# Optimization experiments

Hardware: AMD Instinct MI355X
Metric: run time of the kernel (lower is better)

Reference implementation:

```python
"""Hybrid bidirectional encoder trunk (Hymba-style parallel head groups).

Each layer:
  h   = RMSNorm_pre(x)
  p   = h @ w_in                      # single combined input projection, columns split among groups
  yc  = short gated conv mixer on p[..., :3*D_CONV]   (8 heads x 64 channels)
  yf  = Re(2-D DFT over (positions, 64 group channels)) on p[..., 3*D_CONV:]  (8 channel groups x 64)
  m   = concat(HeadRMSNorm(yc), HeadRMSNorm(yf)) @ w_out
  x   = x + RMSNorm_post(m)
  f   = relu(RMSNorm_pre2(x) @ w_up)^2 @ w_down
  x   = x + RMSNorm_post2(f)

Inputs:  x_prompt (BATCH, SEQ, D_MODEL), x_sample (DEC_BATCH, DEC_SEQ, D_MODEL), per-layer weights stacked on a leading DEPTH axis.
Outputs: (y_prompt (BATCH, SEQ, D_MODEL), y_sample (DEC_BATCH, DEC_SEQ, D_MODEL)).
"""
import jax, jax.numpy as jnp
from jax import lax

D_MODEL = 1024
BATCH = 2
SEQ = 16384
DEPTH = 4
DEC_BATCH = 8
DEC_SEQ = 8192

D_MIX = D_MODEL
HEAD_DIM = 64
D_CONV = D_MIX // 2
D_FOURIER = D_MIX - D_CONV
N_CONV_HEADS = D_CONV // HEAD_DIM
N_FOURIER_GROUPS = D_FOURIER // HEAD_DIM
CONV_WIDTH = 3
D_FF = 4 * D_MODEL
D_IN_PROJ = 3 * D_CONV + D_FOURIER
EPS = 1e-6


def rms_norm(x, g):
    xf = x.astype(jnp.float32)
    y = xf * lax.rsqrt(jnp.mean(xf * xf, axis=-1, keepdims=True) + EPS)
    return (y * g.astype(jnp.float32)).astype(x.dtype)


def head_rms_norm(u, g, n_heads):
    b, s, d = u.shape
    uf = u.astype(jnp.float32).reshape(b, s, n_heads, d // n_heads)
    uf = uf * lax.rsqrt(jnp.mean(uf * uf, axis=-1, keepdims=True) + EPS)
    return (uf.reshape(b, s, d) * g.astype(jnp.float32)).astype(u.dtype)


def short_conv_mixer(u, conv_w):
    gate_b, gate_c, v = jnp.split(u, 3, axis=-1)
    z = gate_c * v
    zp = jnp.pad(z, ((0, 0), (1, 1), (0, 0)))
    conv = zp[:, :-2] * conv_w[0] + zp[:, 1:-1] * conv_w[1] + zp[:, 2:] * conv_w[2]
    return gate_b * conv


def fourier_mixer(u):
    b, s, d = u.shape
    ug = u.astype(jnp.float32).reshape(b, s, N_FOURIER_GROUPS, HEAD_DIM)
    yg = jnp.fft.fftn(ug, axes=(1, 3), norm="ortho").real
    return yg.reshape(b, s, d).astype(u.dtype)


def encoder_layer(x, g_mix_pre, w_in, conv_w, g_conv_out, g_fourier_out, w_out,
                  g_mix_post, g_mlp_pre, w_up, w_down, g_mlp_post):
    h = rms_norm(x, g_mix_pre)
    p = jnp.einsum("bsd,de->bse", h, w_in)
    yc = short_conv_mixer(p[..., :3 * D_CONV], conv_w)
    yf = fourier_mixer(p[..., 3 * D_CONV:])
    merged = jnp.concatenate(
        [head_rms_norm(yc, g_conv_out, N_CONV_HEADS),
         head_rms_norm(yf, g_fourier_out, N_FOURIER_GROUPS)], axis=-1)
    m = jnp.einsum("bse,ed->bsd", merged, w_out)
    x = x + rms_norm(m, g_mix_post)
    h2 = rms_norm(x, g_mlp_pre)
    a = jax.nn.relu(jnp.einsum("bsd,df->bsf", h2, w_up))
    f = jnp.einsum("bsf,fd->bsd", a * a, w_down)
    return x + rms_norm(f, g_mlp_post)


def run_trunk(x, g_mix_pre, w_in, conv_w, g_conv_out, g_fourier_out, w_out,
              g_mix_post, g_mlp_pre, w_up, w_down, g_mlp_post):
    for l in range(DEPTH):
        x = encoder_layer(x, g_mix_pre[l], w_in[l], conv_w[l], g_conv_out[l],
                          g_fourier_out[l], w_out[l], g_mix_post[l], g_mlp_pre[l],
                          w_up[l], w_down[l], g_mlp_post[l])
    return x


def setup_inputs(seed: int = 0) -> dict:
    key = jax.random.key(seed)
    ks = jax.random.split(key, 13)
    f32 = jnp.float32

    def gain(k, d):
        return 1.0 + 0.05 * jax.random.normal(k, (DEPTH, d), f32)

    return {
        "x_prompt": jax.random.normal(ks[0], (BATCH, SEQ, D_MODEL), f32),
        "x_sample": jax.random.normal(ks[1], (DEC_BATCH, DEC_SEQ, D_MODEL), f32),
        "g_mix_pre": gain(ks[2], D_MODEL),
        "w_in": jax.random.normal(ks[3], (DEPTH, D_MODEL, D_IN_PROJ), f32) * D_MODEL ** -0.5,
        "conv_w": jax.random.normal(ks[4], (DEPTH, CONV_WIDTH, D_CONV), f32) * CONV_WIDTH ** -0.5,
        "g_conv_out": gain(ks[5], D_CONV),
        "g_fourier_out": gain(ks[6], D_FOURIER),
        "w_out": jax.random.normal(ks[7], (DEPTH, D_MIX, D_MODEL), f32) * D_MIX ** -0.5,
        "g_mix_post": gain(ks[8], D_MODEL),
        "g_mlp_pre": gain(ks[9], D_MODEL),
        "w_up": jax.random.normal(ks[10], (DEPTH, D_MODEL, D_FF), f32) * D_MODEL ** -0.5,
        "w_down": jax.random.normal(ks[11], (DEPTH, D_FF, D_MODEL), f32) * D_FF ** -0.5,
        "g_mlp_post": gain(ks[12], D_MODEL),
    }


def reference(x_prompt, x_sample, g_mix_pre, w_in, conv_w, g_conv_out, g_fourier_out,
              w_out, g_mix_post, g_mlp_pre, w_up, w_down, g_mlp_post):
    y_prompt = run_trunk(x_prompt, g_mix_pre, w_in, conv_w, g_conv_out, g_fourier_out,
                         w_out, g_mix_post, g_mlp_pre, w_up, w_down, g_mlp_post)
    y_sample = run_trunk(x_sample, g_mix_pre, w_in, conv_w, g_conv_out, g_fourier_out,
                         w_out, g_mix_post, g_mlp_pre, w_up, w_down, g_mlp_post)
    return (y_prompt, y_sample)
```

## Files before the change

### kernel.hip

```cpp
#include <hip/hip_runtime.h>
#include <hip/hip_cooperative_groups.h>
#include <cstdio>
namespace cg = cooperative_groups;

#define LAS __attribute__((address_space(3)))
typedef unsigned short bf16_t;
typedef short bf16x8 __attribute__((ext_vector_type(8)));
typedef float f32x4 __attribute__((ext_vector_type(4)));
typedef float f32x2 __attribute__((ext_vector_type(2)));
typedef unsigned u32x4 __attribute__((ext_vector_type(4)));
typedef unsigned u32x2 __attribute__((ext_vector_type(2)));

constexpr int D = 1024, DIN = 2048, DFF = 4096, NL = 4;
constexpr int SP = 16384, BP = 2, SS = 8192, BS = 8;
constexpr int TP = BP * SP, TS = BS * SS, T = TP + TS;
constexpr float EPS = 1e-6f;
constexpr int NCH = 2;
constexpr int TCH = T / NCH;

constexpr size_t MiB = (size_t)1 << 20;
constexpr size_t WS_W = 1 * MiB;
constexpr size_t WL_IN = 0, WL_OUT = 4 * MiB, WL_UP = 6 * MiB, WL_DN = 14 * MiB, WL_SZ = 22 * MiB;
constexpr size_t WS_X = WS_W + NL * WL_SZ;
constexpr size_t WS_H = WS_X + (size_t)T * D * 2;
constexpr size_t WS_INTER = WS_H + (size_t)T * D * 2;
constexpr size_t WS_MF = WS_INTER + (size_t)T * 256 * 8;
constexpr size_t WS_RS = WS_MF + (size_t)T * D * 2;
constexpr size_t WS_END = WS_RS + 1 * MiB;

constexpr int LDS_STAGE = 131072, LDS_MISC = 139264, LDS_BYTES = LDS_MISC + 4096;
constexpr int NTHREADS = 512, NWAVES = 8;

struct Params {
    const float* xp; const float* xs; const float* g_mix_pre; const float* w_in; const float* conv_w;
    const float* g_conv_out; const float* g_fourier_out; const float* w_out; const float* g_mix_post;
    const float* g_mlp_pre; const float* w_up; const float* w_down; const float* g_mlp_post;
    float* out; unsigned char* ws;
};

__device__ __forceinline__ unsigned cvt_pk_bf16(float lo, float hi) { unsigned r; asm volatile("v_cvt_pk_bf16_f32 %0, %1, %2" : "=v"(r) : "v"(lo), "v"(hi)); return r; }
__device__ __forceinline__ float bf_lo(unsigned w) { return __uint_as_float(w << 16); }
__device__ __forceinline__ float bf_hi(unsigned w) { return __uint_as_float(w & 0xffff0000u); }
__device__ __forceinline__ float wave_sum(float v) {
#pragma unroll
    for (int o = 1; o < 64; o <<= 1) v += __shfl_xor(v, o);
    return v;
}
__device__ __forceinline__ void load8(const bf16_t* ptr, float (&v)[8]) {
    const u32x4 q = *(const u32x4*)ptr;
    v[0] = bf_lo(q.x); v[1] = bf_hi(q.x); v[2] = bf_lo(q.y); v[3] = bf_hi(q.y); v[4] = bf_lo(q.z); v[5] = bf_hi(q.z); v[6] = bf_lo(q.w); v[7] = bf_hi(q.w);
}

namespace pg8 {
constexpr int BM = 256, BK = 64, HALF = 128, HTB = HALF * BK * 2, STAGE_BYTES = 8 * HTB, NXCD = 8, WGM = 8;
__device__ __forceinline__ int lds_byte(int r, int c) { const int st = (r >> 4) * 2 + (c >> 5), rr = r & 15, cc = c & 31, ob = rr * 64 + cc * 2; return st * 1024 + (ob ^ (((ob >> 9) & 1) << 5)); }
__device__ __forceinline__ void stage_rc(int b, int& R, int& C) { const int st = b / 1024, sb = b % 1024, swz = sb ^ (((sb >> 9) & 1) << 5); R = (st >> 1) * 16 + swz / 64; C = (st & 1) * 32 + (swz % 64) / 2; }
__device__ __forceinline__ int perm32(int rho) { const int n = rho >> 4, i = rho & 15; return 8 * (i >> 2) + 4 * n + (i & 3); }

struct Unit { int pm, pn; };
struct Gemm { const bf16_t* A; const bf16_t* Bt; int M, N, K; };

struct StaticOrder {
    int nM, nN, nwg, G, c;
    __device__ void init(int M, int N, int G_, int c_) { nM = M / BM; nN = N / BM; nwg = nM * nN; G = G_; c = c_; }
    __device__ bool next(int i, Unit& u) const {
        const long L = (long)i * G + c; if (L >= nwg) return false;
        int wgid = (int)L; { const int q = nwg / NXCD, r = nwg % NXCD, xcd = wgid % NXCD, off = wgid / NXCD; wgid = (xcd < r ? xcd * (q + 1) : r * (q + 1) + (xcd - r) * q) + off; }
        const int nig = WGM * nN, gid = wgid / nig, fm = gid * WGM, gsz = (nM - fm) < WGM ? (nM - fm) : WGM;
        u.pm = fm + ((wgid % nig) % gsz); u.pn = (wgid % nig) / gsz; return true;
    }
};

struct EpiBf16 {
    bf16_t* O; int ldc; int act; const float* rs;
    __device__ __forceinline__ void operator()(const f32x4 (&acc)[2][2][4][2], const Unit& u, int wr, int wc, int fr, int fq) const {
        const int row0 = u.pm * BM + wr * 64 + fr; const int col0 = u.pn * BM + wc * 32 + 8 * fq;
#pragma unroll
        for (int ai = 0; ai < 2; ++ai)
#pragma unroll
            for (int m = 0; m < 4; ++m) { bf16_t* rowp = O + (size_t)(row0 + ai * HALF + m * 16) * ldc + col0; const float sc = rs ? rs[row0 + ai * HALF + m * 16] : 1.f;
#pragma unroll
                for (int bj = 0; bj < 2; ++bj) { f32x4 v0 = acc[ai][bj][m][0] * sc, v1 = acc[ai][bj][m][1] * sc;
                    if (act) {
#pragma unroll
                        for (int j = 0; j < 4; ++j) { const float a0 = fmaxf(v0[j], 0.f), a1 = fmaxf(v1[j], 0.f); v0[j] = a0 * a0; v1[j] = a1 * a1; } }
                    u32x4 w; w.x = cvt_pk_bf16(v0[0], v0[1]); w.y = cvt_pk_bf16(v0[2], v0[3]); w.z = cvt_pk_bf16(v1[0], v1[1]); w.w = cvt_pk_bf16(v1[2], v1[3]);
                    *(u32x4*)(rowp + bj * HALF) = w; } }
    }
};

template <class Epi, class Sched>
__device__ __forceinline__ void gemm_phase(LAS unsigned char* lds, const Gemm g, const Sched& S, const Epi& E) {
    int tid_ = threadIdx.x; asm volatile("" : "+v"(tid_));
    const int tid = tid_, wid = __builtin_amdgcn_readfirstlane(tid >> 6), lane = tid & 63, wr = wid >> 2, wc = wid & 3, fr = lane & 15, fq = lane >> 4;
    const int K = g.K, nt = K / BK;
    unsigned voffA[2], voffB[2];
#pragma unroll
    for (int i = 0; i < 2; ++i) { int R, C; stage_rc(tid * 16 + i * 8192, R, C); const int Rb = (R & ~31) + perm32(R & 31);
        voffA[i] = (unsigned)(R * K + C) * 2u; voffB[i] = (unsigned)(Rb * K + C) * 2u; }
    const size_t kstep = (size_t)(BK * 2);
    const size_t hstep = (size_t)HALF * K * 2;
    const size_t tstep = 2 * hstep;
    const unsigned ldsw = (unsigned)wid * 1024u;
    const int aoff = lds_byte(wr * 64 + fr, fq * 8), boff = lds_byte(wc * 32 + fr, fq * 8);
#define PG8_SA(b, h) (((b) * 2 + (h)) * HTB)
#define PG8_SB(b, h) ((4 + (b) * 2 + (h)) * HTB)
#define PG8_STAGE(bufoff, gbase, voff) do { _Pragma("unroll") for (int _i = 0; _i < 2; ++_i) \
        __builtin_amdgcn_global_load_lds((const unsigned*)((const char*)(gbase) + (voff)[_i]), (LAS unsigned*)(lds + (bufoff) + ldsw + _i * 8192), 16, 0, 0); } while (0)
#define PG8_LDA(dst, b, h) do { _Pragma("unroll") for (int m = 0; m < 4; ++m) _Pragma("unroll") for (int k = 0; k < 2; ++k) dst[m][k] = *(const LAS bf16x8*)(lds + PG8_SA(b, h) + aoff + m * 2048 + k * 1024); } while (0)
#define PG8_LDB(dst, b, h) do { _Pragma("unroll") for (int n = 0; n < 2; ++n) _Pragma("unroll") for (int k = 0; k < 2; ++k) dst[n][k] = *(const LAS bf16x8*)(lds + PG8_SB(b, h) + boff + n * 2048 + k * 1024); } while (0)
#define PG8_MMA(ai, bj, At, Bt) do { __builtin_amdgcn_s_setprio(1); _Pragma("unroll") for (int m = 0; m < 4; ++m) _Pragma("unroll") for (int n = 0; n < 2; ++n) _Pragma("unroll") for (int k = 0; k < 2; ++k) \
        acc[ai][bj][m][n] = __builtin_amdgcn_mfma_f32_16x16x32_bf16(Bt[n][k], At[m][k], acc[ai][bj][m][n], 0, 0, 0); __builtin_amdgcn_s_setprio(0); } while (0)
#define PG8_WAIT_V(n) asm volatile("s_waitcnt vmcnt(" #n ")" ::: "memory")
#define PG8_WAIT_L(n) asm volatile("s_waitcnt lgkmcnt(" #n ")" ::: "memory")
#define PG8_BAR __builtin_amdgcn_s_barrier()
#define PG8_SCHED __builtin_amdgcn_sched_barrier(0)
    Unit cur, nxt; int ui = 0;
    if (!S.next(0, cur)) return;
    f32x4 acc[2][2][4][2];
#pragma unroll
    for (int a = 0; a < 2; ++a)
#pragma unroll
        for (int b = 0; b < 2; ++b)
#pragma unroll
            for (int m = 0; m < 4; ++m)
#pragma unroll
                for (int n = 0; n < 2; ++n) acc[a][b][m][n] = (f32x4){0.f, 0.f, 0.f, 0.f};
    bf16x8 At[4][2], B0[2][2], B1[2][2];
    const char* cA = (const char*)g.A + (size_t)cur.pm * tstep; const char* cB = (const char*)g.Bt + (size_t)cur.pn * tstep;
    PG8_STAGE(PG8_SB(0, 0), cB, voffB); PG8_STAGE(PG8_SA(0, 0), cA, voffA); PG8_STAGE(PG8_SB(0, 1), cB + hstep, voffB); PG8_STAGE(PG8_SA(0, 1), cA + hstep, voffA);
    if (wr == 1) PG8_BAR;
    PG8_WAIT_V(4); PG8_BAR;
    PG8_STAGE(PG8_SB(1, 0), cB + kstep, voffB); PG8_STAGE(PG8_SA(1, 0), cA + kstep, voffA); PG8_STAGE(PG8_SB(1, 1), cB + hstep + kstep, voffB);
    PG8_WAIT_V(6); PG8_BAR;
    for (;;) {
        const bool has_next = S.next(ui + 1, nxt);
        const char* nA = has_next ? (const char*)g.A + (size_t)nxt.pm * tstep : cA; const char* nB = has_next ? (const char*)g.Bt + (size_t)nxt.pn * tstep : cB;
        for (int t = 0; t < nt; t += 2) {
            const bool last = (t == nt - 2);
            const char* a1 = cA + (size_t)(t + 1) * kstep;
            const char* a2 = last ? nA : cA + (size_t)(t + 2) * kstep; const char* b2 = last ? nB : cB + (size_t)(t + 2) * kstep;
            const char* a3 = a2 + kstep; const char* b3 = b2 + kstep;
            PG8_LDB(B0, 0, 0); PG8_SCHED; PG8_LDA(At, 0, 0); PG8_STAGE(PG8_SA(1, 1), a1 + hstep, voffA);
            PG8_WAIT_L(8); PG8_BAR; PG8_WAIT_L(0); PG8_MMA(0, 0, At, B0); PG8_BAR; PG8_SCHED;
            PG8_LDB(B1, 0, 1); PG8_STAGE(PG8_SB(0, 0), b2, voffB);
            PG8_BAR; PG8_WAIT_L(0); PG8_MMA(0, 1, At, B1); PG8_BAR;
            PG8_LDA(At, 0, 1); PG8_STAGE(PG8_SA(0, 0), a2, voffA);
            PG8_BAR; PG8_WAIT_L(0); PG8_MMA(1, 0, At, B0); PG8_BAR; PG8_SCHED;
            PG8_STAGE(PG8_SB(0, 1), b2 + hstep, voffB);
            PG8_WAIT_V(6); PG8_BAR; PG8_MMA(1, 1, At, B1); PG8_BAR;
            PG8_LDB(B0, 1, 0); PG8_SCHED; PG8_LDA(At, 1, 0); PG8_STAGE(PG8_SA(0, 1), a2 + hstep, voffA);
            PG8_WAIT_L(8); PG8_BAR; PG8_WAIT_L(0); PG8_MMA(0, 0, At, B0); PG8_BAR; PG8_SCHED;
            PG8_LDB(B1, 1, 1); PG8_STAGE(PG8_SB(1, 0), b3, voffB);
            PG8_BAR; PG8_WAIT_L(0); PG8_MMA(0, 1, At, B1); PG8_BAR;
            PG8_LDA(At, 1, 1); PG8_STAGE(PG8_SA(1, 0), a3, voffA);
            PG8_BAR; PG8_WAIT_L(0); PG8_MMA(1, 0, At, B0); PG8_BAR; PG8_SCHED;
            PG8_STAGE(PG8_SB(1, 1), b3 + hstep, voffB);
            PG8_WAIT_V(6); PG8_BAR; PG8_MMA(1, 1, At, B1); PG8_BAR;
        }
        E(acc, cur, wr, wc, fr, fq);
        if (!has_next) break;
#pragma unroll
        for (int a = 0; a < 2; ++a)
#pragma unroll
            for (int b = 0; b < 2; ++b)
#pragma unroll
                for (int m = 0; m < 4; ++m)
#pragma unroll
                    for (int n = 0; n < 2; ++n) acc[a][b][m][n] = (f32x4){0.f, 0.f, 0.f, 0.f};
        cur = nxt; cA = nA; cB = nB; ++ui;
    }
    PG8_WAIT_V(0);
    if (wr == 0) PG8_BAR;
    PG8_BAR;
#undef PG8_SA
#undef PG8_SB
#undef PG8_STAGE
#undef PG8_LDA
#undef PG8_LDB
#undef PG8_MMA
#undef PG8_WAIT_V
#undef PG8_WAIT_L
#undef PG8_BAR
#undef PG8_SCHED
}
}

__device__ __forceinline__ void p0_transpose_item(const float* W, int K, int ldN, int nblk, bf16_t* WT, const float* gain, LAS float* scr, int item, int lane) {
    const int kb = item / nblk, nb = item % nblk, k0 = 64 * kb, n0 = 32 * nb;
#pragma unroll 8
    for (int i = 0; i < 32; ++i) { const int kk = 2 * i + (lane >> 5); const float gk = gain ? gain[k0 + kk] : 1.f;
        scr[kk * 33 + (lane & 31)] = W[(size_t)(k0 + kk) * ldN + n0 + (lane & 31)] * gk; }
    asm volatile("s_waitcnt lgkmcnt(0)" ::: "memory");
    const int c = lane & 7;
#pragma unroll
    for (int j = 0; j < 4; ++j) { const int n = (lane >> 3) + 8 * j; const LAS float* s = scr + (8 * c) * 33 + n;
        u32x4 o; o.x = cvt_pk_bf16(s[0 * 33], s[1 * 33]); o.y = cvt_pk_bf16(s[2 * 33], s[3 * 33]); o.z = cvt_pk_bf16(s[4 * 33], s[5 * 33]); o.w = cvt_pk_bf16(s[6 * 33], s[7 * 33]);
        *(u32x4*)(WT + (size_t)(n0 + n) * K + k0 + 8 * c) = o; }
    asm volatile("s_waitcnt lgkmcnt(0)" ::: "memory");
}
__device__ __forceinline__ void p0_fold_item(const float* Win  , const float* gpre, bf16_t* WT  , const LAS float* tab, int item, int lane) {
    const int kb = item >> 3, g = item & 7, k = kb * 64 + lane;
    const float gk = gpre[k] * 0.125f;
    const f32x4* src = (const f32x4*)(Win + (size_t)k * DIN + 1536 + g * 64);
    float row[64];
#pragma unroll
    for (int i = 0; i < 16; ++i) { const f32x4 v = src[i]; row[4 * i] = v.x * gk; row[4 * i + 1] = v.y * gk; row[4 * i + 2] = v.z * gk; row[4 * i + 3] = v.w * gk; }
    for (int j = 0; j < 64; ++j) {
        const int cj = (j == 0) ? 0 : (j == 1 ? 32 : (j >> 1)), off = (j >= 2 && (j & 1)) ? 16 : 0;
        float acc = 0.f;
#pragma unroll
        for (int d = 0; d < 64; ++d) acc += row[d] * tab[(cj * d + off) & 63];
        WT[(size_t)(1536 + g * 64 + j) * D + k] = (bf16_t)(cvt_pk_bf16(acc, 0.f) & 0xffffu);
    }
}
__device__ __forceinline__ void x_row_init(const float* xrow, bf16_t* orow, float* rs, int lane) {
    const f32x4* xr = (const f32x4*)xrow + lane;
    f32x4 v[4]; float s = 0.f;
#pragma unroll
    for (int j = 0; j < 4; ++j) { v[j] = xr[64 * j]; s += (v[j].x * v[j].x + v[j].y * v[j].y) + (v[j].z * v[j].z + v[j].w * v[j].w); }
    const float rstd = rsqrtf(wave_sum(s) * (1.f / D) + EPS);
    u32x2* o8 = (u32x2*)orow + lane;
#pragma unroll
    for (int j = 0; j < 4; ++j) { u32x2 w; w.x = cvt_pk_bf16(v[j].x, v[j].y); w.y = cvt_pk_bf16(v[j].z, v[j].w); o8[64 * j] = w; }
    if (lane == 0) *rs = rstd;
}

template <int NR>
__device__ __forceinline__ void row_pass_rows(bf16_t* X, const bf16_t* MF, const float* gain, float* rs, float* outf, int t0, int lane) {
    u32x4 xa[NR][2], ma[NR][2];
#pragma unroll
    for (int r = 0; r < NR; ++r) { const u32x4* xr = (const u32x4*)(X + (size_t)(t0 + r) * D); const u32x4* mr = (const u32x4*)(MF + (size_t)(t0 + r) * D);
        xa[r][0] = xr[lane]; xa[r][1] = xr[64 + lane]; ma[r][0] = mr[lane]; ma[r][1] = mr[64 + lane]; }
    float g[16];
    { const f32x4* g0 = (const f32x4*)(gain + lane * 8); const f32x4* g1 = (const f32x4*)(gain + 512 + lane * 8);
#pragma unroll
      for (int h = 0; h < 2; ++h) { const f32x4 a = g0[h], b = g1[h];
#pragma unroll
        for (int k = 0; k < 4; ++k) { g[4 * h + k] = a[k]; g[8 + 4 * h + k] = b[k]; } } }
#pragma unroll
    for (int r = 0; r < NR; ++r) {
        float x[16], m[16];
#pragma unroll
        for (int h = 0; h < 2; ++h) { const u32x4 xq = xa[r][h], mq = ma[r][h];
            x[8 * h + 0] = bf_lo(xq.x); x[8 * h + 1] = bf_hi(xq.x); x[8 * h + 2] = bf_lo(xq.y); x[8 * h + 3] = bf_hi(xq.y); x[8 * h + 4] = bf_lo(xq.z); x[8 * h + 5] = bf_hi(xq.z); x[8 * h + 6] = bf_lo(xq.w); x[8 * h + 7] = bf_hi(xq.w);
            m[8 * h + 0] = bf_lo(mq.x); m[8 * h + 1] = bf_hi(mq.x); m[8 * h + 2] = bf_lo(mq.y); m[8 * h + 3] = bf_hi(mq.y); m[8 * h + 4] = bf_lo(mq.z); m[8 * h + 5] = bf_hi(mq.z); m[8 * h + 6] = bf_lo(mq.w); m[8 * h + 7] = bf_hi(mq.w); }
        float sm = 0.f;
#pragma unroll
        for (int k = 0; k < 16; ++k) sm += m[k] * m[k];
        const float rm = rsqrtf(wave_sum(sm) * (1.f / D) + EPS);
        float s1 = 0.f;
#pragma unroll
        for (int k = 0; k < 16; ++k) { x[k] = x[k] + m[k] * rm * g[k]; s1 += x[k] * x[k]; }
        if (outf) {
            f32x4* o = (f32x4*)(outf + (size_t)(t0 + r) * D);
            o[lane * 2] = (f32x4){x[0], x[1], x[2], x[3]}; o[lane * 2 + 1] = (f32x4){x[4], x[5], x[6], x[7]};
            o[128 + lane * 2] = (f32x4){x[8], x[9], x[10], x[11]}; o[128 + lane * 2 + 1] = (f32x4){x[12], x[13], x[14], x[15]};
        } else {
            const float r1 = rsqrtf(wave_sum(s1) * (1.f / D) + EPS);
            u32x4* xo = (u32x4*)(X + (size_t)(t0 + r) * D);
            u32x4 w0, w1;
            w0.x = cvt_pk_bf16(x[0], x[1]); w0.y = cvt_pk_bf16(x[2], x[3]); w0.z = cvt_pk_bf16(x[4], x[5]); w0.w = cvt_pk_bf16(x[6], x[7]);
            w1.x = cvt_pk_bf16(x[8], x[9]); w1.y = cvt_pk_bf16(x[10], x[11]); w1.z = cvt_pk_bf16(x[12], x[13]); w1.w = cvt_pk_bf16(x[14], x[15]);
            xo[lane] = w0; xo[64 + lane] = w1;
            if (lane == 0) rs[t0 + r] = r1;
        }
    }
}

__device__ __forceinline__ void conv_wave_item(const bf16_t* p, const float* cw, bf16_t* Hm, int t0, int pos0, int S, int lane) {
    float w0[8], w1[8], w2[8];
    { const f32x4* a = (const f32x4*)(cw + lane * 8); const f32x4* b = (const f32x4*)(cw + 512 + lane * 8); const f32x4* c = (const f32x4*)(cw + 1024 + lane * 8);
#pragma unroll
      for (int h = 0; h < 2; ++h) { const f32x4 va = a[h], vb = b[h], vc = c[h];
#pragma unroll
        for (int k = 0; k < 4; ++k) { w0[4 * h + k] = va[k]; w1[4 * h + k] = vb[k]; w2[4 * h + k] = vc[k]; } } }
    float zp[8], zc[8], zn[8], ga[8], gb[8];
    const bf16_t* base = p + (size_t)t0 * DIN + lane * 8;
    if (pos0 == 0) {
#pragma unroll
        for (int k = 0; k < 8; ++k) zp[k] = 0.f;
    } else { load8(base - DIN + 512, ga); load8(base - DIN + 1024, gb);
#pragma unroll
        for (int k = 0; k < 8; ++k) zp[k] = ga[k] * gb[k]; }
    load8(base + 512, ga); load8(base + 1024, gb);
#pragma unroll
    for (int k = 0; k < 8; ++k) zc[k] = ga[k] * gb[k];
#pragma unroll 4
    for (int i = 0; i < 16; ++i) {
        const bf16_t* r = base + (size_t)i * DIN;
        if (pos0 + i + 1 == S) {
#pragma unroll
            for (int k = 0; k < 8; ++k) zn[k] = 0.f;
        } else { load8(r + DIN + 512, ga); load8(r + DIN + 1024, gb);
#pragma unroll
            for (int k = 0; k < 8; ++k) zn[k] = ga[k] * gb[k]; }
        load8(r, gb);
        float y[8], ss = 0.f;
#pragma unroll
        for (int k = 0; k < 8; ++k) { y[k] = gb[k] * (zp[k] * w0[k] + zc[k] * w1[k] + zn[k] * w2[k]); ss += y[k] * y[k]; }
        ss += __shfl_xor(ss, 1); ss += __shfl_xor(ss, 2); ss += __shfl_xor(ss, 4);
        const float rs = rsqrtf(ss * (1.f / 64.f) + EPS);
        u32x4 o; o.x = cvt_pk_bf16(y[0] * rs, y[1] * rs); o.y = cvt_pk_bf16(y[2] * rs, y[3] * rs); o.z = cvt_pk_bf16(y[4] * rs, y[5] * rs); o.w = cvt_pk_bf16(y[6] * rs, y[7] * rs);
        *(u32x4*)(Hm + (size_t)(t0 + i) * D + lane * 8) = o;
#pragma unroll
        for (int k = 0; k < 8; ++k) { zp[k] = zc[k]; zc[k] = zn[k]; }
    }
}

constexpr int XSTR = 272;
constexpr int RSTR = 34;
constexpr int LDS_XT = 0, LDS_R = 36864, LDS_OST = 106496;
#define LBAR() do { asm volatile("s_waitcnt lgkmcnt(0)" ::: "memory"); __builtin_amdgcn_s_barrier(); asm volatile("" ::: "memory"); } while (0)
__device__ __forceinline__ int seq_base(int bs) { return bs < BP ? bs * SP : TP + (bs - BP) * SS; }

__device__ __forceinline__ void dft_frags(bf16x8 (&Br)[4], bf16x8 (&Bi)[4], int log2n, int kt, int lane) {
    const int N = 1 << log2n, k = 16 * kt + (lane & 15); const float sc = 2.f / (float)N;
#pragma unroll
    for (int ks = 0; ks < 4; ++ks) { u32x4 wr, wi;
#pragma unroll
        for (int e2 = 0; e2 < 4; ++e2) { float c0, s0, c1, s1; const int n0 = 32 * ks + 8 * (lane >> 4) + 2 * e2;
            sincospif(-(float)((n0 * k) & (N - 1)) * sc, &s0, &c0); sincospif(-(float)(((n0 + 1) * k) & (N - 1)) * sc, &s1, &c1);
            wr[e2] = cvt_pk_bf16(c0, c1); wi[e2] = cvt_pk_bf16(s0, s1); }
        Br[ks] = __builtin_bit_cast(bf16x8, wr); Bi[ks] = __builtin_bit_cast(bf16x8, wi); }
}
__device__ __forceinline__ void xt_write(LAS unsigned char* xt, int rp, int ch, const u32x4 va, const u32x4 vb) {
    LAS unsigned char* base = xt + (8 * ch) * XSTR + ((((rp >> 2) ^ ch) << 4) + (rp & 3) * 4);
#pragma unroll
    for (int e2 = 0; e2 < 4; ++e2) {
        *(LAS unsigned*)(base + (2 * e2) * XSTR) = (va[e2] & 0xffffu) | (vb[e2] << 16);
        *(LAS unsigned*)(base + (2 * e2 + 1) * XSTR) = (va[e2] >> 16) | (vb[e2] & 0xffff0000u); }
}
__device__ __forceinline__ void dft_mfma(const LAS unsigned char* xt, int log2n, const bf16x8 (&Br)[4], const bf16x8 (&Bi)[4], f32x4 (&Pa)[4], f32x4 (&Qa)[4], int lane) {
#pragma unroll
    for (int it = 0; it < 4; ++it) { Pa[it] = (f32x4){0.f, 0.f, 0.f, 0.f}; Qa[it] = (f32x4){0.f, 0.f, 0.f, 0.f}; }
#pragma unroll
    for (int ks = 0; ks < 4; ++ks) if (ks < (1 << (log2n - 5))) {
#pragma unroll
        for (int it = 0; it < 4; ++it) { const int col = 16 * it + (lane & 15), gr = 4 * ks + (lane >> 4);
            const bf16x8 a = *(const LAS bf16x8*)(xt + col * XSTR + ((gr ^ (col >> 3)) << 4));
            Pa[it] = __builtin_amdgcn_mfma_f32_16x16x32_bf16(a, Br[ks], Pa[it], 0, 0, 0);
            Qa[it] = __builtin_amdgcn_mfma_f32_16x16x32_bf16(a, Bi[ks], Qa[it], 0, 0, 0); } }
}

__device__ __forceinline__ void p1_decode(int item, int& bs, int& g, int& n2, int& S, int& log2N2) {
    if (item < 2048) { bs = item >> 10; const int r = item & 1023; n2 = r >> 3; g = r & 7; S = SP; log2N2 = 7; }
    else { const int it = item - 2048; bs = BP + (it >> 9); const int r = it & 511; n2 = r >> 3; g = r & 7; S = SS; log2N2 = 6; }
}
__device__ __forceinline__ void p1_load(const bf16_t* p, int item, int rp, int ch, u32x4& va, u32x4& vb) {
    int bs, g, n2, S, l2; p1_decode(item, bs, g, n2, S, l2);
    const bf16_t* src = p + (size_t)(seq_base(bs) + ((2 * rp) << l2) + n2) * DIN + 1536 + g * 64 + ch * 8;
    va = *(const u32x4*)src; vb = *(const u32x4*)(src + ((size_t)DIN << l2));
}
__device__ __forceinline__ void fft_pass1(const bf16_t* p, bf16_t* inter, LAS unsigned char* lds, int bid, int G, int tid) {
    constexpr int NP1 = 2048 + 4096;
    const int lane = tid & 63, wave = __builtin_amdgcn_readfirstlane(tid >> 6), rp = tid >> 3, ch = tid & 7;
    bf16x8 Br[4], Bi[4]; dft_frags(Br, Bi, 7, wave, lane);
    u32x4 va, vb;
    if (bid < NP1) p1_load(p, bid, rp, ch, va, vb);
    int par = 0;
    for (int item = bid; item < NP1; item += G, par ^= 1) {
        LAS unsigned char* xt = lds + LDS_XT + par * (64 * XSTR);
        xt_write(xt, rp, ch, va, vb);
        if (item + G < NP1) p1_load(p, item + G, rp, ch, va, vb);
        LBAR();
        f32x4 Pa[4], Qa[4]; dft_mfma(xt, 7, Br, Bi, Pa, Qa, lane);
        int bs, g, n2, S, l2; p1_decode(item, bs, g, n2, S, l2);
        const int k1 = 16 * wave + (lane & 15), quad = lane >> 4;
        float sn, cs; sincospif(-2.0f * (float)(n2 * k1) / (float)S, &sn, &cs);
        bf16_t* dst = inter + ((size_t)seq_base(bs) * 8 + (size_t)g * S + ((size_t)k1 << l2) + n2) * 64 + 4 * quad;
#pragma unroll
        for (int it = 0; it < 4; ++it) {
            const float r0 = Pa[it][0] - Qa[it][1], i0 = Pa[it][1] + Qa[it][0], r1 = Pa[it][2] - Qa[it][3], i1 = Pa[it][3] + Qa[it][2];
            u32x2 w; w.x = cvt_pk_bf16(r0 * cs - i0 * sn, r0 * sn + i0 * cs); w.y = cvt_pk_bf16(r1 * cs - i1 * sn, r1 * sn + i1 * cs);
            *(u32x2*)(dst + 16 * it) = w; }
    }
    LBAR();
}

__device__ __forceinline__ void p2_decode(int item, int& bs, int& g, int& k1a, int& k1b, int& ip) {
    int r;
    if (item < 1024) { bs = item >> 9; r = item & 511; } else { const int it = item - 1024; bs = BP + (it >> 9); r = it & 511; }
    g = r >> 6; ip = r & 63; k1a = ip; k1b = ip == 0 ? 64 : 128 - ip;
}
template <int LOG2N>
__device__ __forceinline__ void fft_pass2(const bf16_t* inter, bf16_t* Hm, LAS unsigned char* lds, int item0, int item_end, int G, int tid) {
    constexpr int N2 = 1 << LOG2N, NTASK = N2 / 64, S = (LOG2N == 7) ? SP : SS;
    const int lane = tid & 63, wave = __builtin_amdgcn_readfirstlane(tid >> 6);
    bf16x8 Br[4], Bi[4]; dft_frags(Br, Bi, LOG2N, LOG2N == 7 ? wave : (wave & 3), lane);
    u32x4 va[NTASK], vb[NTASK];
#define P2_LOAD(item_) do { int bs_, g_, ka_, kb_, ip_; p2_decode(item_, bs_, g_, ka_, kb_, ip_); \
        const bf16_t* ib_ = inter + ((size_t)seq_base(bs_) * 8 + (size_t)g_ * S) * 64; \
        _Pragma("unroll") for (int j = 0; j < NTASK; ++j) { const int q = tid + NTHREADS * j, h = q / (4 * N2), r = q % (4 * N2), rp = r >> 3, ch = r & 7; \
            const bf16_t* src = ib_ + ((size_t)((h ? kb_ : ka_) * N2 + 2 * rp)) * 64 + ch * 8; va[j] = *(const u32x4*)src; vb[j] = *(const u32x4*)(src + 64); } } while (0)
    if (item0 < item_end) P2_LOAD(item0);
    LAS f32x2* R = (LAS f32x2*)(lds + LDS_R);
    LAS bf16_t* Ost = (LAS bf16_t*)(lds + LDS_OST);
    const float sc = rsqrtf((float)S);
    for (int item = item0; item < item_end; item += G) {
#pragma unroll
        for (int j = 0; j < NTASK; ++j) { const int q = tid + NTHREADS * j, h = q / (4 * N2), r = q % (4 * N2);
            xt_write(lds + LDS_XT + h * (64 * XSTR), r >> 3, r & 7, va[j], vb[j]); }
        if (item + G < item_end) P2_LOAD(item + G);
        LBAR();
        {
            f32x4 Pa[4], Qa[4]; const int quad = lane >> 4;
#pragma unroll
            for (int hh = 0; hh < (LOG2N == 7 ? 2 : 1); ++hh) {
                const int h = (LOG2N == 7) ? hh : (wave >> 2), kt = (LOG2N == 7) ? wave : (wave & 3);
                dft_mfma(lds + LDS_XT + h * (64 * XSTR), LOG2N, Br, Bi, Pa, Qa, lane);
                LAS f32x2* Rr = R + (h * N2 + 16 * kt + (lane & 15)) * RSTR + 2 * quad;
#pragma unroll
                for (int it = 0; it < 4; ++it)
                    *(LAS f32x4*)(Rr + 8 * it) = (f32x4){Pa[it][0] - Qa[it][1], Pa[it][1] + Qa[it][0], Pa[it][2] - Qa[it][3], Pa[it][3] + Qa[it][2]};
            }
        }
        LBAR();
        int bs, g, k1a, k1b, ip; p2_decode(item, bs, g, k1a, k1b, ip);
        const int tb = seq_base(bs);
        for (int idx = tid; idx < 2 * N2 * 32; idx += NTHREADS) {
            const int c = idx & 31, tl = idx >> 5, h = tl >> LOG2N, k2 = tl & (N2 - 1);
            const int ph = (ip == 0) ? h : 1 - h;
            const int k2p = (ip == 0 && h == 0) ? ((N2 - k2) & (N2 - 1)) : (N2 - 1 - k2);
            const f32x2 own = R[(h * N2 + k2) * RSTR + c], par = R[(ph * N2 + k2p) * RSTR + c];
            float v1 = (c == 0) ? 0.5f * (own.x + par.x) : own.x, v2 = (c == 0) ? 0.5f * (own.y + par.y) : par.x;
            v1 *= sc; v2 *= sc;
            float ss = v1 * v1 + v2 * v2;
            ss += __shfl_xor(ss, 1); ss += __shfl_xor(ss, 2); ss += __shfl_xor(ss, 4); ss += __shfl_xor(ss, 8); ss += __shfl_xor(ss, 16);
            const float rs = rsqrtf(ss * (1.f / 64.f) + EPS);
            Ost[tl * 64 + c] = (bf16_t)(cvt_pk_bf16(v1 * rs, 0.f) & 0xffffu);
            Ost[tl * 64 + (c == 0 ? 32 : 64 - c)] = (bf16_t)(cvt_pk_bf16(v2 * rs, 0.f) & 0xffffu);
        }
        LBAR();
        for (int idx = tid; idx < 2 * N2 * 8; idx += NTHREADS) {
            const int tl = idx >> 3, ch = idx & 7, h = tl >> LOG2N, k2 = tl & (N2 - 1);
            const int tok = tb + (h ? k1b : k1a) + 128 * k2;
            *(u32x4*)(Hm + (size_t)tok * D + 512 + g * 64 + ch * 8) = ((const LAS u32x4*)Ost)[idx];
        }
    }
    LBAR();
#undef P2_LOAD
}

#define XB_TMO      128
#define XB_XCNT(j)  (256  + 64 * (j))
#define XB_XSUB(j)  (1280 + 64 * (j))
#define XB_XGEN(j)  (2304 + 64 * (j))
#define XB_TOP      3328
#define XB_TOPGEN   3392
#define XCD_BAR_WORDS 3456
#define XB_SPIN_CAP (1u << 20)
__device__ __forceinline__ unsigned xb_ld(unsigned* p)              { return __hip_atomic_load(p, __ATOMIC_RELAXED, __HIP_MEMORY_SCOPE_AGENT); }
__device__ __forceinline__ unsigned xb_add(unsigned* p, unsigned v) { return __hip_atomic_fetch_add(p, v, __ATOMIC_RELAXED, __HIP_MEMORY_SCOPE_AGENT); }
__device__ __forceinline__ unsigned xb_xcc_id() { return (unsigned)__builtin_amdgcn_s_getreg((3 << 11) | 20) & 0xFu; }
#define XB_SPIN(cond, bar) do { unsigned _sp = 0; while (cond) { __builtin_amdgcn_s_sleep(1); \
    if ((++_sp & 255u) == 0u) { if (xb_ld(&(bar)[XB_TMO])) break; if (_sp > XB_SPIN_CAP) { atomicAdd(&(bar)[XB_TMO], 1u); break; } } } } while (0)
struct XcdBarrier { unsigned* bar; unsigned x; volatile LAS unsigned* st; };
__device__ __forceinline__ XcdBarrier xcd_barrier_post(unsigned* bar, volatile LAS unsigned* st) {
    XcdBarrier b; b.bar = bar; b.x = xb_xcc_id(); b.st = st;
    if (threadIdx.x == 0) (void)xb_add(&bar[XB_XCNT(b.x)], 1u);
    return b;
}
__device__ __forceinline__ void xcd_barrier_complete(unsigned* bar, unsigned x, unsigned& nloc, unsigned& nx) {
    const unsigned G = gridDim.x * gridDim.y * gridDim.z;
    unsigned sum, cnt, mine, sp = 0u;
    for (;;) {
        sum = 0u; cnt = 0u; mine = 0u;
#pragma unroll
        for (unsigned j = 0; j < 16; ++j) { const unsigned c = xb_ld(&bar[XB_XCNT(j)]); sum += c; cnt += (c > 0u) ? 1u : 0u; mine = (j == x) ? c : mine; }
        if (sum == G) break;
        __builtin_amdgcn_s_sleep(1);
        if ((++sp & 255u) == 0u) { if (xb_ld(&bar[XB_TMO])) break; if (sp > XB_SPIN_CAP) { atomicAdd(&bar[XB_TMO], 1u); break; } }
    }
    nloc = mine > 0u ? mine : 1u; nx = cnt > 0u ? cnt : 1u;
}
__device__ __forceinline__ void xcd_barrier(const XcdBarrier& b) {
    asm volatile("s_waitcnt vmcnt(0)" ::: "memory");
    __syncthreads();
    if (threadIdx.x == 0) {
        unsigned* bar = b.bar;
        __builtin_amdgcn_s_waitcnt(0);
        unsigned nloc = b.st[0], nx = b.st[1];
        if (nloc == 0u) { xcd_barrier_complete(bar, b.x, nloc, nx); b.st[0] = nloc; b.st[1] = nx; }
        const unsigned old = xb_add(&bar[XB_XSUB(b.x)], 1u);
        const unsigned gen = old / nloc;
        if (old + 1u == (gen + 1u) * nloc) {
            __builtin_amdgcn_fence(__ATOMIC_RELEASE, "agent");
            asm volatile("s_waitcnt vmcnt(0)" ::: "memory");
            const unsigned og = xb_add(&bar[XB_TOP], 1u);
            const unsigned tg = og / nx;
            if (og + 1u == (tg + 1u) * nx) xb_add(&bar[XB_TOPGEN], 1u);
            else XB_SPIN(xb_ld(&bar[XB_TOPGEN]) == tg, bar);
            __builtin_amdgcn_fence(__ATOMIC_ACQUIRE, "agent");
            xb_add(&bar[XB_XGEN(b.x)], 1u);
            asm volatile("s_waitcnt vmcnt(0)" ::: "memory");
        } else {
            XB_SPIN(xb_ld(&bar[XB_XGEN(b.x)]) == gen, bar);
            __builtin_amdgcn_fence(__ATOMIC_ACQUIRE, "agent");
            asm volatile("s_waitcnt vmcnt(0)" ::: "memory");
        }
    }
    __syncthreads();
}

__global__ void __launch_bounds__(NTHREADS, 2) fwd_megakernel(Params P) {
    extern __shared__ __attribute__((aligned(16))) unsigned char shm[];
    cg::grid_group grid = cg::this_grid();
    LAS unsigned char* lds = (LAS unsigned char*)shm;
    const int G = gridDim.x, bid = blockIdx.x, NGW = G * NWAVES;
#define FRESH() int tid = threadIdx.x; asm volatile("" : "+v"(tid)); const int lane = tid & 63, wave = __builtin_amdgcn_readfirstlane(tid >> 6), gw = bid * NWAVES + wave; (void)lane; (void)gw
#define TAB ((LAS float*)(lds + LDS_MISC))
    { FRESH();
      if (tid < 64) TAB[tid] = cospif((float)tid * (1.f / 32.f));
      if (tid < 4) ((volatile LAS unsigned*)(lds + LDS_MISC + 1024))[tid] = 0u; }
    __syncthreads();
    const XcdBarrier xbar = xcd_barrier_post((unsigned*)P.ws, (volatile LAS unsigned*)(lds + LDS_MISC + 1024));
#define GSYNC() xcd_barrier(xbar)

    unsigned char* ws = P.ws;
#define Xb ((bf16_t*)(ws + WS_X))
#define Hb ((bf16_t*)(ws + WS_H))
#define Pb ((bf16_t*)P.out)
#define Ib ((bf16_t*)(ws + WS_INTER))
#define MFb ((bf16_t*)(ws + WS_MF))
#define Ab ((bf16_t*)P.out)
#define RSb ((float*)(ws + WS_RS))

    {
        FRESH();
        LAS float* scr = (LAS float*)(lds + wave * 8704);
        constexpr int I_IN = 16 * 48, I_OUT = 16 * 32, I_UP = 16 * 128, I_DN = 64 * 32, I_F = 128, I_L = I_IN + I_OUT + I_UP + I_DN + I_F;
        for (int it = gw; it < NL * I_L; it += NGW) {
            const int l = it / I_L; int r = it % I_L;
            bf16_t* Wl = (bf16_t*)(ws + WS_W + (size_t)l * WL_SZ);
            const float* win = P.w_in + (size_t)l * D * DIN;
            if (r < I_IN) { p0_transpose_item(win, D, DIN, 48, Wl + WL_IN / 2, P.g_mix_pre + l * D, scr, r, lane); continue; } r -= I_IN;
            if (r < I_OUT) {
                const int kb = r / 32; const float* gsrc = kb < 8 ? P.g_conv_out + l * 512 : P.g_fourier_out + l * 512 - 512;
                p0_transpose_item(P.w_out + (size_t)l * D * D, D, D, 32, Wl + WL_OUT / 2, gsrc, scr, r, lane); continue; } r -= I_OUT;
            if (r < I_UP) { p0_transpose_item(P.w_up + (size_t)l * D * DFF, D, DFF, 128, Wl + WL_UP / 2, P.g_mlp_pre + l * D, scr, r, lane); continue; } r -= I_UP;
            if (r < I_DN) { p0_transpose_item(P.w_down + (size_t)l * DFF * D, DFF, D, 32, Wl + WL_DN / 2, nullptr, scr, r, lane); continue; } r -= I_DN;
            p0_fold_item(win, P.g_mix_pre + l * D, Wl + WL_IN / 2, TAB, r, lane);
        }
        for (int t = gw; t < T; t += NGW) x_row_init(t < TP ? P.xp + (size_t)t * D : P.xs + (size_t)(t - TP) * D, Xb + (size_t)t * D, RSb + t, lane);
    }
    grid.sync();

    for (int l = 0; l < NL; ++l) {
        const bf16_t* Wl = (const bf16_t*)(ws + WS_W + (size_t)l * WL_SZ);
        { pg8::Gemm g{Xb, Wl + WL_IN / 2, T, DIN, D}; pg8::StaticOrder S; S.init(T, DIN, G, bid); pg8::EpiBf16 E{Pb, DIN, 0, RSb};
          pg8::gemm_phase(lds, g, S, E); }
        GSYNC();
        {
            FRESH();
            constexpr int NCONV = T / 128;
            for (int it = bid; it < NCONV; it += G) { const int t0 = it * 128 + wave * 16; const int S = t0 < TP ? SP : SS; const int pos0 = t0 < TP ? (t0 & (SP - 1)) : ((t0 - TP) & (SS - 1));
                conv_wave_item(Pb, P.conv_w + (size_t)l * 3 * 512, Hb, t0, pos0, S, lane); }
            fft_pass1(Pb, Ib, lds, bid, G, tid);
        }
        GSYNC();
        { FRESH(); fft_pass2<7>(Ib, Hb, lds, bid, 1024, G, tid); }
        { FRESH(); fft_pass2<6>(Ib, Hb, lds, 1024 + bid, 1024 + 4096, G, tid); }
        GSYNC();
        { pg8::Gemm g{Hb, Wl + WL_OUT / 2, T, D, D}; pg8::StaticOrder S; S.init(T, D, G, bid); pg8::EpiBf16 E{MFb, D, 0, nullptr};
          pg8::gemm_phase(lds, g, S, E); }
        GSYNC();
        { FRESH();
          for (int t = gw * 4; t < T; t += NGW * 4) row_pass_rows<4>(Xb, MFb, P.g_mix_post + l * D, RSb, nullptr, t, lane); }
        GSYNC();
        for (int ch = 0; ch < NCH; ++ch) {
            { pg8::Gemm g{Xb + (size_t)ch * TCH * D, Wl + WL_UP / 2, TCH, DFF, D}; pg8::StaticOrder S; S.init(TCH, DFF, G, bid); pg8::EpiBf16 E{Ab, DFF, 1, RSb + ch * TCH};
              pg8::gemm_phase(lds, g, S, E); }
            GSYNC();
            { pg8::Gemm g{Ab, Wl + WL_DN / 2, TCH, D, DFF}; pg8::StaticOrder S; S.init(TCH, D, G, bid); pg8::EpiBf16 E{MFb + (size_t)ch * TCH * D, D, 0, nullptr};
              pg8::gemm_phase(lds, g, S, E); }
            GSYNC();
        }
        { FRESH();
          float* outf = (l + 1 < NL) ? nullptr : P.out;
          for (int t = gw * 4; t < T; t += NGW * 4) row_pass_rows<4>(Xb, MFb, P.g_mlp_post + l * D, RSb, outf, t, lane); }
        if (l + 1 < NL) GSYNC();
    }
}

extern "C" void kernel_launch(void* const* d_in, const int* in_sizes, int n_in, void* d_out, int out_size, void* d_ws, size_t ws_size, hipStream_t stream) {
    static int grid_blocks = 0;
    if (grid_blocks == 0) {
        if (n_in != 13 || out_size != T * D || ws_size < WS_END) { fprintf(stderr, "kernel_launch: unexpected shapes (n_in %d, out %d, ws %zu, need %zu)\n", n_in, out_size, ws_size, (size_t)WS_END); grid_blocks = -1; return; }
        int dev = 0, cus = 0, per_cu = 0;
        hipGetDevice(&dev);
        hipDeviceGetAttribute(&cus, hipDeviceAttributeMultiprocessorCount, dev);
        if (hipFuncSetAttribute((const void*)fwd_megakernel, hipFuncAttributeMaxDynamicSharedMemorySize, LDS_BYTES) != hipSuccess) { fprintf(stderr, "kernel_launch: hipFuncSetAttribute failed\n"); grid_blocks = -1; return; }
        hipOccupancyMaxActiveBlocksPerMultiprocessor(&per_cu, (const void*)fwd_megakernel, NTHREADS, LDS_BYTES);
        if (per_cu < 1) { fprintf(stderr, "kernel_launch: occupancy query says %d blocks per CU\n", per_cu); per_cu = 1; }
        grid_blocks = cus * per_cu;
    }
    if (grid_blocks < 0) return;
    Params p{};
    p.xp = (const float*)d_in[0]; p.xs = (const float*)d_in[1]; p.g_mix_pre = (const float*)d_in[2]; p.w_in = (const float*)d_in[3]; p.conv_w = (const float*)d_in[4];
    p.g_conv_out = (const float*)d_in[5]; p.g_fourier_out = (const float*)d_in[6]; p.w_out = (const float*)d_in[7]; p.g_mix_post = (const float*)d_in[8];
    p.g_mlp_pre = (const float*)d_in[9]; p.w_up = (const float*)d_in[10]; p.w_down = (const float*)d_in[11]; p.g_mlp_post = (const float*)d_in[12];
    p.out = (float*)d_out; p.ws = (unsigned char*)d_ws;
    if (hipMemsetAsync(d_ws, 0, 16384, stream) != hipSuccess) { fprintf(stderr, "kernel_launch: memset failed\n"); return; }
    void* args[] = {&p};
    hipError_t e = hipLaunchCooperativeKernel((const void*)fwd_megakernel, dim3(grid_blocks), dim3(NTHREADS), args, LDS_BYTES, stream);
    if (e != hipSuccess) fprintf(stderr, "cooperative launch failed: %s (grid %d)\n", hipGetErrorString(e), grid_blocks);
}
```

Baseline: 11.16 ms.

## Run MLP up/down GEMMs over all tokens with split output buffers

Replaces the two-chunk MLP loop with single up and down GEMM phases over all tokens. Each GEMM now splits its A operand and output between two buffers (workspace H region and the output buffer) by row-panel index. The per-row rms scale is no longer applied in the up-projection epilogue; because relu-squared is degree-2 homogeneous, the post-MLP norm absorbs that scale by adjusting epsilon. This cuts two grid syncs per layer and gives each GEMM phase larger, better-balanced work, at the cost of unscaled bf16 intermediates with a wider dynamic range and an eps rescale that must be exactly right.

```diff
diff --git a/kernel.hip b/kernel.hip
--- a/kernel.hip
+++ b/kernel.hip
@@ -58,7 +58,7 @@
 __device__ __forceinline__ int perm32(int rho) { const int n = rho >> 4, i = rho & 15; return 8 * (i >> 2) + 4 * n + (i & 3); }
 
 struct Unit { int pm, pn; };
-struct Gemm { const bf16_t* A; const bf16_t* Bt; int M, N, K; };
+struct Gemm { const bf16_t* A; const bf16_t* Bt; int M, N, K; const bf16_t* A2; int split; };
 
 struct StaticOrder {
     int nM, nN, nwg, G, c;
@@ -72,13 +72,14 @@
 };
 
 struct EpiBf16 {
-    bf16_t* O; int ldc; int act; const float* rs;
+    bf16_t* O; int ldc; int act; const float* rs; bf16_t* O2; int split;
     __device__ __forceinline__ void operator()(const f32x4 (&acc)[2][2][4][2], const Unit& u, int wr, int wc, int fr, int fq) const {
-        const int row0 = u.pm * BM + wr * 64 + fr; const int col0 = u.pn * BM + wc * 32 + 8 * fq;
+        const bool lo = u.pm < split; bf16_t* Ob = lo ? O : O2;
+        const int grow0 = u.pm * BM + wr * 64 + fr, row0 = grow0 - (lo ? 0 : split * BM); const int col0 = u.pn * BM + wc * 32 + 8 * fq;
 #pragma unroll
         for (int ai = 0; ai < 2; ++ai)
 #pragma unroll
-            for (int m = 0; m < 4; ++m) { bf16_t* rowp = O + (size_t)(row0 + ai * HALF + m * 16) * ldc + col0; const float sc = rs ? rs[row0 + ai * HALF + m * 16] : 1.f;
+            for (int m = 0; m < 4; ++m) { bf16_t* rowp = Ob + (size_t)(row0 + ai * HALF + m * 16) * ldc + col0; const float sc = rs ? rs[grow0 + ai * HALF + m * 16] : 1.f;
 #pragma unroll
                 for (int bj = 0; bj < 2; ++bj) { f32x4 v0 = acc[ai][bj][m][0] * sc, v1 = acc[ai][bj][m][1] * sc;
                     if (act) {
@@ -127,7 +128,8 @@
 #pragma unroll
                 for (int n = 0; n < 2; ++n) acc[a][b][m][n] = (f32x4){0.f, 0.f, 0.f, 0.f};
     bf16x8 At[4][2], B0[2][2], B1[2][2];
-    const char* cA = (const char*)g.A + (size_t)cur.pm * tstep; const char* cB = (const char*)g.Bt + (size_t)cur.pn * tstep;
+#define PG8_APANEL(pm_) ((const char*)(((pm_) < g.split ? (unsigned long long)g.A : (unsigned long long)g.A2 - (unsigned long long)g.split * tstep) + (unsigned long long)(pm_) * tstep))
+    const char* cA = PG8_APANEL(cur.pm); const char* cB = (const char*)g.Bt + (size_t)cur.pn * tstep;
     PG8_STAGE(PG8_SB(0, 0), cB, voffB); PG8_STAGE(PG8_SA(0, 0), cA, voffA); PG8_STAGE(PG8_SB(0, 1), cB + hstep, voffB); PG8_STAGE(PG8_SA(0, 1), cA + hstep, voffA);
     if (wr == 1) PG8_BAR;
     PG8_WAIT_V(4); PG8_BAR;
@@ -135,7 +137,7 @@
     PG8_WAIT_V(6); PG8_BAR;
     for (;;) {
         const bool has_next = S.next(ui + 1, nxt);
-        const char* nA = has_next ? (const char*)g.A + (size_t)nxt.pm * tstep : cA; const char* nB = has_next ? (const char*)g.Bt + (size_t)nxt.pn * tstep : cB;
+        const char* nA = has_next ? PG8_APANEL(nxt.pm) : cA; const char* nB = has_next ? (const char*)g.Bt + (size_t)nxt.pn * tstep : cB;
         for (int t = 0; t < nt; t += 2) {
             const bool last = (t == nt - 2);
             const char* a1 = cA + (size_t)(t + 1) * kstep;
@@ -173,6 +175,7 @@
     PG8_WAIT_V(0);
     if (wr == 0) PG8_BAR;
     PG8_BAR;
+#undef PG8_APANEL
 #undef PG8_SA
 #undef PG8_SB
 #undef PG8_STAGE
@@ -227,7 +230,7 @@
 }
 
 template <int NR>
-__device__ __forceinline__ void row_pass_rows(bf16_t* X, const bf16_t* MF, const float* gain, float* rs, float* outf, int t0, int lane) {
+__device__ __forceinline__ void row_pass_rows(bf16_t* X, const bf16_t* MF, const float* gain, float* rs, float* outf, bool unscaled, int t0, int lane) {
     u32x4 xa[NR][2], ma[NR][2];
 #pragma unroll
     for (int r = 0; r < NR; ++r) { const u32x4* xr = (const u32x4*)(X + (size_t)(t0 + r) * D); const u32x4* mr = (const u32x4*)(MF + (size_t)(t0 + r) * D);
@@ -248,7 +251,8 @@
         float sm = 0.f;
 #pragma unroll
         for (int k = 0; k < 16; ++k) sm += m[k] * m[k];
-        const float rm = rsqrtf(wave_sum(sm) * (1.f / D) + EPS);
+        float eps_eff = EPS; if (unscaled) { const float rr = rs[t0 + r], r2 = rr * rr; eps_eff = EPS / (r2 * r2); }
+        const float rm = rsqrtf(wave_sum(sm) * (1.f / D) + eps_eff);
         float s1 = 0.f;
 #pragma unroll
         for (int k = 0; k < 16; ++k) { x[k] = x[k] + m[k] * rm * g[k]; s1 += x[k] * x[k]; }
@@ -523,7 +527,8 @@
 #define Pb ((bf16_t*)P.out)
 #define Ib ((bf16_t*)(ws + WS_INTER))
 #define MFb ((bf16_t*)(ws + WS_MF))
-#define Ab ((bf16_t*)P.out)
+#define A0b ((bf16_t*)(ws + WS_H))
+#define A1b ((bf16_t*)P.out)
 #define RSb ((float*)(ws + WS_RS))
 
     {
@@ -548,7 +553,7 @@
 
     for (int l = 0; l < NL; ++l) {
         const bf16_t* Wl = (const bf16_t*)(ws + WS_W + (size_t)l * WL_SZ);
-        { pg8::Gemm g{Xb, Wl + WL_IN / 2, T, DIN, D}; pg8::StaticOrder S; S.init(T, DIN, G, bid); pg8::EpiBf16 E{Pb, DIN, 0, RSb};
+        { pg8::Gemm g{Xb, Wl + WL_IN / 2, T, DIN, D, nullptr, 1 << 20}; pg8::StaticOrder S; S.init(T, DIN, G, bid); pg8::EpiBf16 E{Pb, DIN, 0, RSb, nullptr, 1 << 20};
           pg8::gemm_phase(lds, g, S, E); }
         GSYNC();
         {
@@ -562,23 +567,21 @@
         { FRESH(); fft_pass2<7>(Ib, Hb, lds, bid, 1024, G, tid); }
         { FRESH(); fft_pass2<6>(Ib, Hb, lds, 1024 + bid, 1024 + 4096, G, tid); }
         GSYNC();
-        { pg8::Gemm g{Hb, Wl + WL_OUT / 2, T, D, D}; pg8::StaticOrder S; S.init(T, D, G, bid); pg8::EpiBf16 E{MFb, D, 0, nullptr};
+        { pg8::Gemm g{Hb, Wl + WL_OUT / 2, T, D, D, nullptr, 1 << 20}; pg8::StaticOrder S; S.init(T, D, G, bid); pg8::EpiBf16 E{MFb, D, 0, nullptr, nullptr, 1 << 20};
           pg8::gemm_phase(lds, g, S, E); }
         GSYNC();
         { FRESH();
-          for (int t = gw * 4; t < T; t += NGW * 4) row_pass_rows<4>(Xb, MFb, P.g_mix_post + l * D, RSb, nullptr, t, lane); }
+          for (int t = gw * 4; t < T; t += NGW * 4) row_pass_rows<4>(Xb, MFb, P.g_mix_post + l * D, RSb, nullptr, false, t, lane); }
         GSYNC();
-        for (int ch = 0; ch < NCH; ++ch) {
-            { pg8::Gemm g{Xb + (size_t)ch * TCH * D, Wl + WL_UP / 2, TCH, DFF, D}; pg8::StaticOrder S; S.init(TCH, DFF, G, bid); pg8::EpiBf16 E{Ab, DFF, 1, RSb + ch * TCH};
-              pg8::gemm_phase(lds, g, S, E); }
-            GSYNC();
-            { pg8::Gemm g{Ab, Wl + WL_DN / 2, TCH, D, DFF}; pg8::StaticOrder S; S.init(TCH, D, G, bid); pg8::EpiBf16 E{MFb + (size_t)ch * TCH * D, D, 0, nullptr};
-              pg8::gemm_phase(lds, g, S, E); }
-            GSYNC();
-        }
+        { pg8::Gemm g{Xb, Wl + WL_UP / 2, T, DFF, D, nullptr, 1 << 20}; pg8::StaticOrder S; S.init(T, DFF, G, bid); pg8::EpiBf16 E{A0b, DFF, 1, nullptr, A1b, TCH / 256};
+          pg8::gemm_phase(lds, g, S, E); }
+        GSYNC();
+        { pg8::Gemm g{A0b, Wl + WL_DN / 2, T, D, DFF, A1b, TCH / 256}; pg8::StaticOrder S; S.init(T, D, G, bid); pg8::EpiBf16 E{MFb, D, 0, nullptr, nullptr, 1 << 20};
+          pg8::gemm_phase(lds, g, S, E); }
+        GSYNC();
         { FRESH();
           float* outf = (l + 1 < NL) ? nullptr : P.out;
-          for (int t = gw * 4; t < T; t += NGW * 4) row_pass_rows<4>(Xb, MFb, P.g_mlp_post + l * D, RSb, outf, t, lane); }
+          for (int t = gw * 4; t < T; t += NGW * 4) row_pass_rows<4>(Xb, MFb, P.g_mlp_post + l * D, RSb, outf, true, t, lane); }
         if (l + 1 < NL) GSYNC();
     }
 }
```

Result: faster. 10.86 ms (-2.7%).
